# Kernel tuning notes

Measured on AMD Instinct MI355X. Metric: run time of the kernel, lower is better.

## Reference

```python
import jax, jax.numpy as jnp
from jax import lax

D_MODEL = 1024
BATCH = 2
SEQ = 8192
DEPTH = 1
DEC_BATCH = 32
DEC_SEQ = 16

CHUNK = 64
N_META = 16
NORM_EPS = 1e-6
RW_HEADS = 16
RW_HEAD_DIM = 64
RW_WIDTH = RW_HEADS * RW_HEAD_DIM
RW_DECAY_RANK = 64
RW_A_RANK = 64
RW_SHIFT_WIDTH = 3 * RW_WIDTH + RW_DECAY_RANK + RW_A_RANK
RW_GN_EPS = 64e-5
GD_HEADS = 8
GD_HEAD_DIM = 128
GD_WIDTH = GD_HEADS * GD_HEAD_DIM
GD_CONV = 4
GD_CONV_WIDTH = 3 * GD_WIDTH
N_BRANCH = 2
OFF_RW_SHIFT = 0
OFF_RW_GATE = OFF_RW_SHIFT + RW_SHIFT_WIDTH
OFF_GD_CONV = OFF_RW_GATE + RW_WIDTH
OFF_GD_BETA = OFF_GD_CONV + GD_CONV_WIDTH
OFF_GD_ALPHA = OFF_GD_BETA + GD_HEADS
OFF_GD_GATE = OFF_GD_ALPHA + GD_HEADS
OFF_MERGE = OFF_GD_GATE + GD_WIDTH
PROJ_WIDTH = OFF_MERGE + N_BRANCH * D_MODEL


def rmsnorm(x, gain, eps=NORM_EPS):
    xf = x.astype(jnp.float32)
    y = xf * lax.rsqrt(jnp.mean(xf * xf, axis=-1, keepdims=True) + eps)
    return (y * gain.astype(jnp.float32)).astype(x.dtype)


def l2norm(x, eps=1e-6):
    return x * lax.rsqrt(jnp.sum(x * x, axis=-1, keepdims=True) + eps)


def _heads(t, n_heads):
    return t.reshape(t.shape[:-1] + (n_heads, -1))


def rwkv7_branch(xs, gate, S0, p):
    B, T, _ = xs.shape
    f32 = jnp.float32
    xs = xs.astype(f32)
    r, k, v, wl, al = jnp.split(xs, [RW_WIDTH, 2 * RW_WIDTH, 3 * RW_WIDTH, 3 * RW_WIDTH + RW_DECAY_RANK], axis=-1)
    w_log = -jax.nn.softplus(-(p['rw_w0'] + jnp.tanh(wl) @ p['rw_w2'])) - 0.5
    decay = jnp.exp(-jnp.exp(w_log))
    a = jax.nn.sigmoid(p['rw_a0'] + al @ p['rw_a2'])
    kk = l2norm(_heads(k * p['rw_k_k'], RW_HEADS))
    k = k * (1.0 + (a - 1.0) * p['rw_k_a'])
    r, k, v, decay, a = (_heads(t, RW_HEADS) for t in (r, k, v, decay, a))

    def step(S, inp):
        r_t, w_t, k_t, v_t, a_t, b_t = inp
        sa = jnp.einsum('bhvk,bhk->bhv', S, a_t)
        S = S * w_t[:, :, None, :] + sa[..., None] * b_t[:, :, None, :] + v_t[..., None] * k_t[:, :, None, :]
        return S, jnp.einsum('bhvk,bhk->bhv', S, r_t)

    time_major = lambda t: jnp.moveaxis(t, 1, 0)
    S, y = lax.scan(step, S0.astype(f32), tuple(time_major(t) for t in (r, decay, k, v, -kk, kk * a)))
    y = jnp.moveaxis(y, 0, 1)
    mean = jnp.mean(y, axis=-1, keepdims=True)
    var = jnp.mean(jnp.square(y - mean), axis=-1, keepdims=True)
    y = ((y - mean) * lax.rsqrt(var + RW_GN_EPS)).reshape(B, T, RW_WIDTH) * p['rw_ln_w'] + p['rw_ln_b']
    bonus = jnp.sum(r * k * p['rw_r_k'], axis=-1, keepdims=True) * v
    y = (y + bonus.reshape(B, T, RW_WIDTH)) * jax.nn.silu(gate.astype(f32))
    return y, S


def gdn_chunk(S, inp):
    q, k, v, g, beta = inp
    L = q.shape[1]
    q, k, v = (jnp.swapaxes(t, 1, 2) for t in (q, k, v))
    g, beta = jnp.swapaxes(g, 1, 2), jnp.swapaxes(beta, 1, 2)
    G = jnp.cumsum(g, axis=-1)
    idx = jnp.arange(L)
    incl = idx[:, None] >= idx[None, :]
    strict = idx[:, None] > idx[None, :]
    decay = jnp.exp(jnp.where(incl, G[..., :, None] - G[..., None, :], -jnp.inf))
    kk = jnp.einsum('bhik,bhjk->bhij', k, k)
    A = jnp.eye(L, dtype=jnp.float32) + jnp.where(strict, beta[..., :, None] * decay * kk, 0.0)
    rhs = jnp.concatenate([(beta * jnp.exp(G))[..., None] * k, beta[..., None] * v], axis=-1)
    sol = lax.linalg.triangular_solve(A, rhs, left_side=True, lower=True, unit_diagonal=True)
    W, U = sol[..., :GD_HEAD_DIM], sol[..., GD_HEAD_DIM:]
    delta = U - jnp.einsum('bhik,bhkv->bhiv', W, S)
    qk = jnp.einsum('bhik,bhjk->bhij', q, k) * decay
    o = jnp.exp(G)[..., None] * jnp.einsum('bhik,bhkv->bhiv', q, S) + jnp.einsum('bhij,bhjv->bhiv', qk, delta)
    G_last = G[..., -1:]
    S_new = jnp.exp(G_last)[..., None] * S + jnp.einsum('bhjk,bhjv->bhkv', k * jnp.exp(G_last - G)[..., None], delta)
    return S_new, jnp.swapaxes(o, 1, 2)


def gdn_sequence(S, q, k, v, g, beta, n_lead):
    B = q.shape[0]
    outs = []
    if n_lead:
        S, o = gdn_chunk(S, tuple(t[:, :n_lead] for t in (q, k, v, g, beta)))
        outs.append(o)
    rest = [t[:, n_lead:] for t in (q, k, v, g, beta)]
    T = rest[0].shape[1]
    L = min(CHUNK, T)
    n = T // L
    to_blocks = lambda t: jnp.moveaxis(t.reshape((B, n, L) + t.shape[2:]), 1, 0)
    S, o = lax.scan(gdn_chunk, S, tuple(to_blocks(t) for t in rest))
    outs.append(jnp.moveaxis(o, 0, 1).reshape((B, T) + o.shape[3:]))
    return jnp.concatenate(outs, axis=1), S


def gdn_branch(conv_in, conv_prev, beta_logit, alpha_logit, gate, S0, n_lead, p):
    B, T, _ = conv_in.shape
    f32 = jnp.float32
    xp = jnp.concatenate([conv_prev.astype(conv_in.dtype), conv_in], axis=1)
    w = p['gd_conv_w']
    conv = sum(w[i] * xp[:, i:i + T] for i in range(GD_CONV))
    conv_new = xp[:, T:]
    act = jax.nn.silu(conv.astype(f32))
    q, k, v = (_heads(t, GD_HEADS) for t in jnp.split(act, 3, axis=-1))
    q = l2norm(q) * GD_HEAD_DIM ** -0.5
    k = l2norm(k)
    beta = jax.nn.sigmoid(beta_logit.astype(f32))
    g = -jnp.exp(p['gd_a_log'].astype(f32)) * jax.nn.softplus(alpha_logit.astype(f32) + p['gd_dt_bias'])
    o, S = gdn_sequence(S0.astype(f32), q, k, v, g, beta, n_lead)
    o = rmsnorm(o, p['gd_norm_w']).reshape(B, T, GD_WIDTH) * jax.nn.silu(gate.astype(f32))
    return o, conv_new, S


def trunk_layer(h, n_lead, shift_prev, conv_prev, s_rw, s_gd, p):
    B, T, _ = h.shape
    xn = rmsnorm(h, p['norm_pre'])
    proj = xn @ p['w_in']
    ps = proj[..., OFF_RW_SHIFT:OFF_RW_GATE]
    prev = jnp.concatenate([shift_prev[:, None, :].astype(ps.dtype), ps[:, :-1]], axis=1)
    xs = ps + p['rw_mu'] * (prev - ps)
    y_rw, s_rw_new = rwkv7_branch(xs, proj[..., OFF_RW_GATE:OFF_GD_CONV], s_rw, p)
    y_gd, conv_new, s_gd_new = gdn_branch(proj[..., OFF_GD_CONV:OFF_GD_BETA], conv_prev,
                                          proj[..., OFF_GD_BETA:OFF_GD_ALPHA], proj[..., OFF_GD_ALPHA:OFF_GD_GATE],
                                          proj[..., OFF_GD_GATE:OFF_MERGE], s_gd, n_lead, p)
    gates = jax.nn.sigmoid(proj[..., OFF_MERGE:].astype(jnp.float32)).reshape(B, T, N_BRANCH, D_MODEL)
    merged = gates[..., 0, :] * (y_rw @ p['w_out_a']) + gates[..., 1, :] * (y_gd @ p['w_out_b'])
    out = (merged @ p['w_out']).astype(h.dtype)
    h = h + rmsnorm(out, p['norm_post'])
    dt = h.dtype
    return h, (ps[:, -1].astype(dt), s_rw_new.astype(dt), conv_new.astype(dt), s_gd_new.astype(dt))


def setup_inputs(seed: int = 0) -> dict:
    key = jax.random.key(seed)
    ks = iter(jax.random.split(key, 32))
    nrm = lambda shape, s: jax.random.normal(next(ks), shape, jnp.float32) * s
    unif = lambda shape, lo, hi: jax.random.uniform(next(ks), shape, jnp.float32, lo, hi)
    Ly = (DEPTH,)
    return {
        'x_prompt': nrm((BATCH, SEQ, D_MODEL), 1.0),
        'x_sample': nrm((DEC_BATCH, DEC_SEQ, D_MODEL), 1.0),
        'state_rwkv_shift': nrm(Ly + (DEC_BATCH, RW_SHIFT_WIDTH), 1.0),
        'state_rwkv_wkv': nrm(Ly + (DEC_BATCH, RW_HEADS, RW_HEAD_DIM, RW_HEAD_DIM), 0.3),
        'state_gdn_conv': nrm(Ly + (DEC_BATCH, GD_CONV - 1, GD_CONV_WIDTH), 1.0),
        'state_gdn_ssm': nrm(Ly + (DEC_BATCH, GD_HEADS, GD_HEAD_DIM, GD_HEAD_DIM), 0.1),
        'meta_tokens': nrm((N_META, D_MODEL), 1.0),
        'norm_pre': 1.0 + nrm(Ly + (D_MODEL,), 0.05),
        'w_in': nrm(Ly + (D_MODEL, PROJ_WIDTH), D_MODEL ** -0.5),
        'rw_mu': unif(Ly + (RW_SHIFT_WIDTH,), 0.0, 1.0),
        'rw_w0': nrm(Ly + (RW_WIDTH,), 0.5),
        'rw_w2': nrm(Ly + (RW_DECAY_RANK, RW_WIDTH), RW_DECAY_RANK ** -0.5),
        'rw_a0': nrm(Ly + (RW_WIDTH,), 0.5),
        'rw_a2': nrm(Ly + (RW_A_RANK, RW_WIDTH), RW_A_RANK ** -0.5),
        'rw_k_k': 0.85 + nrm(Ly + (RW_WIDTH,), 0.05),
        'rw_k_a': 1.0 + nrm(Ly + (RW_WIDTH,), 0.05),
        'rw_r_k': nrm(Ly + (RW_HEADS, RW_HEAD_DIM), 0.1),
        'rw_ln_w': 1.0 + nrm(Ly + (RW_WIDTH,), 0.05),
        'rw_ln_b': nrm(Ly + (RW_WIDTH,), 0.02),
        'gd_conv_w': nrm(Ly + (GD_CONV, GD_CONV_WIDTH), GD_CONV ** -0.5),
        'gd_a_log': jnp.log(unif(Ly + (GD_HEADS,), 1.0, 8.0)),
        'gd_dt_bias': nrm(Ly + (GD_HEADS,), 0.5) - 2.0,
        'gd_norm_w': 1.0 + nrm(Ly + (GD_HEAD_DIM,), 0.05),
        'w_out_a': nrm(Ly + (RW_WIDTH, D_MODEL), RW_WIDTH ** -0.5),
        'w_out_b': nrm(Ly + (GD_WIDTH, D_MODEL), GD_WIDTH ** -0.5),
        'w_out': nrm(Ly + (D_MODEL, D_MODEL), D_MODEL ** -0.5),
        'norm_post': 1.0 + nrm(Ly + (D_MODEL,), 0.05),
    }


def reference(x_prompt, x_sample, state_rwkv_shift, state_rwkv_wkv, state_gdn_conv, state_gdn_ssm,
              meta_tokens, norm_pre, w_in, rw_mu, rw_w0, rw_w2, rw_a0, rw_a2, rw_k_k, rw_k_a, rw_r_k,
              rw_ln_w, rw_ln_b, gd_conv_w, gd_a_log, gd_dt_bias, gd_norm_w, w_out_a, w_out_b, w_out, norm_post):
    Bp = x_prompt.shape[0]
    dtp = x_prompt.dtype
    meta = jnp.broadcast_to(meta_tokens.astype(dtp)[None], (Bp, N_META, D_MODEL))
    hp = jnp.concatenate([meta, x_prompt], axis=1)
    hs = x_sample
# ... rest of the reference not shown
```

## Files before the change

### kernel.hip

```cpp
#include <hip/hip_runtime.h>
#include <hip/hip_cooperative_groups.h>
#include <stdint.h>
#include <stdio.h>
namespace cg = cooperative_groups;

typedef unsigned short bf16_t;
typedef _Float16 f16;
using bf16x8 = __attribute__((ext_vector_type(8))) short;
using f32x4 = __attribute__((ext_vector_type(4))) float;
using u32x4 = __attribute__((ext_vector_type(4))) unsigned int;
using f32x16 = __attribute__((ext_vector_type(16))) float;
using f16x2 = __attribute__((ext_vector_type(2))) _Float16;
using f16x4 = __attribute__((ext_vector_type(4))) _Float16;
using f16x8 = __attribute__((ext_vector_type(8))) _Float16;

#define DM 1024
#define PW 10384
#define VW 10496
#define PJW 6400
#define GTW 4096
#define NSEG 16
#define TS 512
#define M0 1568
#define MP0 1664
// ... 78 lines not shown
constexpr size_t OW_WtIn = OW_sync + 16384;
constexpr size_t OW_WtA = OW_WtIn + al256((size_t)VW * DM * 2);
constexpr size_t OW_WtB = OW_WtA + al256((size_t)DM * DM * 2);
constexpr size_t OW_WtO = OW_WtB + al256((size_t)DM * DM * 2);
constexpr size_t OW_XN = OW_WtO + al256((size_t)DM * DM * 2);
constexpr size_t OW_PJA = OW_XN + al256((size_t)MP0 * DM * 2);
constexpr size_t OW_YA = OW_PJA + al256((size_t)MP0 * PJW * 2);
constexpr size_t OW_YB = OW_YA + al256((size_t)2 * MP0 * DM * 2);
constexpr size_t OW_MG = OW_YB + al256((size_t)2 * MP0 * DM * 2);
constexpr size_t OW_OUTB = OW_MG + al256((size_t)MP0 * DM * 2);
constexpr size_t OW_TMP = OW_OUTB + al256((size_t)2 * MP0 * DM * 4);
constexpr size_t OW_GT = OW_TMP + al256((size_t)2 * MP0 * DM * 4);
constexpr size_t OW_RWS = OW_GT + al256((size_t)GT_ROWS * GTW * 2);
constexpr size_t OW_GDS = OW_RWS + al256((size_t)SLOT_ROWS * RWS_ROWB);
constexpr size_t OW_RWB = OW_GDS + al256((size_t)SLOT_ROWS * GDS_ROWB + 256);
constexpr size_t OW_YRW = OW_RWB + al256((size_t)SLOT_ROWS * 16 * 4);
constexpr size_t OW_OGD = OW_YRW + al256((size_t)SLOT_ROWS * DM * 4);
constexpr size_t OW_CSH = OW_OGD + al256((size_t)SLOT_ROWS * DM * 4);
constexpr size_t OW_CCV = OW_CSH + al256((size_t)2 * 2 * 3200 * 4);
constexpr size_t OW_END = OW_CCV + al256((size_t)2 * 2 * 3 * 3072 * 4);


__device__ __forceinline__ bf16_t f2bf(float f) {
  uint32_t u = __float_as_uint(f);
  u += 0x7fffu + ((u >> 16) & 1u);
  return (bf16_t)(u >> 16);
}
__device__ __forceinline__ float bf2f(bf16_t h) { return __uint_as_float(((uint32_t)h) << 16); }
__device__ __forceinline__ uint32_t pack2(float a, float b) { return (uint32_t)f2bf(a) | ((uint32_t)f2bf(b) << 16); }
__device__ __forceinline__ float sigmoidf_(float x) { return 1.0f / (1.0f + __expf(-x)); }
__device__ __forceinline__ float siluf_(float x) { return x / (1.0f + __expf(-x)); }
__device__ __forceinline__ float softplusf_(float x) { return fmaxf(x, 0.0f) + log1pf(__expf(-fabsf(x))); }

__device__ __forceinline__ int tid_l() { int t = threadIdx.x; asm volatile("" : "+v"(t)); return t; }
#define LAUNDER_PP asm volatile("" : "+s"(pp))
template <int CTRL>
__device__ __forceinline__ float dppf(float x) {
  return __builtin_bit_cast(float, __builtin_amdgcn_update_dpp(0, __builtin_bit_cast(int, x), CTRL, 0xf, 0xf, true));
}
__device__ __forceinline__ float rowsum16(float x) {
  x += dppf<0xB1>(x);
  x += dppf<0x4E>(x);
  x += dppf<0x141>(x);
  x += dppf<0x140>(x);
  return x;
}
__device__ __forceinline__ float wavesum(float x) {
  x = rowsum16(x);
  x += __shfl_xor(x, 16);
  x += __shfl_xor(x, 32);
  return x;
}

#define SW_XCNT(j) (64 * (1 + (j)))
#define SW_XSUB(j) (64 * (9 + (j)))
#define SW_XGEN(j) (64 * (17 + (j)))
#define SW_TOP (64 * 25)
#define SW_TOPGEN (64 * 26)
#define SW_PRE (64 * 27)
#define SW_SCAN(s) (64 * (28 + (s)))
#define SYNC_BYTES 16384
__device__ __forceinline__ unsigned xb_ld(const unsigned* ptr) {
  return __hip_atomic_load(ptr, __ATOMIC_RELAXED, __HIP_MEMORY_SCOPE_AGENT);
}
__device__ __forceinline__ unsigned xb_add(unsigned* ptr, unsigned v) {
  return __hip_atomic_fetch_add(ptr, v, __ATOMIC_RELAXED, __HIP_MEMORY_SCOPE_AGENT);
}
__device__ __forceinline__ unsigned xcc_id() { return (unsigned)__builtin_amdgcn_s_getreg((3 << 11) | 20) & 0xFu; }
__device__ __forceinline__ void wait_ge(const unsigned* ptr, unsigned target) {
  if (threadIdx.x == 0) {
    while (xb_ld(ptr) < target) __builtin_amdgcn_s_sleep(8);
    __builtin_amdgcn_fence(__ATOMIC_ACQUIRE, "agent");
    asm volatile("s_waitcnt vmcnt(0)" ::: "memory");
  }
  __syncthreads();
}
__device__ __forceinline__ void signal_add(unsigned* ptr) {
  asm volatile("s_waitcnt vmcnt(0)" ::: "memory");
  __syncthreads();
  if (threadIdx.x == 0) {
    __builtin_amdgcn_fence(__ATOMIC_RELEASE, "agent");
    asm volatile("s_waitcnt vmcnt(0)" ::: "memory");
    xb_add(ptr, 1u);
  }
}
__device__ __forceinline__ void worker_barrier(unsigned* bar, const unsigned* lds_cfg) {
  asm volatile("s_waitcnt vmcnt(0)" ::: "memory");
  __syncthreads();
  if (threadIdx.x == 0) {
    const unsigned x = xcc_id() & 7u, nloc = lds_cfg[0], nx = lds_cfg[1];
    const unsigned old = xb_add(&bar[SW_XSUB(x)], 1u);
    const unsigned gen = old / nloc;
    if (old + 1u == (gen + 1u) * nloc) {
      __builtin_amdgcn_fence(__ATOMIC_RELEASE, "agent");
      asm volatile("s_waitcnt vmcnt(0)" ::: "memory");
      const unsigned og = xb_add(&bar[SW_TOP], 1u);
      const unsigned tg = og / nx;
      if (og + 1u == (tg + 1u) * nx) xb_add(&bar[SW_TOPGEN], 1u);
      else while (xb_ld(&bar[SW_TOPGEN]) == tg) __builtin_amdgcn_s_sleep(1);
      __builtin_amdgcn_fence(__ATOMIC_ACQUIRE, "agent");
      xb_add(&bar[SW_XGEN(x)], 1u);
      asm volatile("s_waitcnt vmcnt(0)" ::: "memory");
    } else {
      while (xb_ld(&bar[SW_XGEN(x)]) == gen) __builtin_amdgcn_s_sleep(1);
      __builtin_amdgcn_fence(__ATOMIC_ACQUIRE, "agent");
      asm volatile("s_waitcnt vmcnt(0)" ::: "memory");
    }
  }
  __syncthreads();
}

__device__ __forceinline__ void lds_barrier() {
  asm volatile("s_waitcnt lgkmcnt(0)" ::: "memory");
  __builtin_amdgcn_s_barrier();
  asm volatile("" ::: "memory");
}

__device__ __forceinline__ int seg_M(int seg) { return seg == 0 ? M0 : M1; }
__device__ __forceinline__ int seg_MP(int seg) { return seg == 0 ? MP0 : M1; }
__device__ __forceinline__ int slot_row0(int seg) { int s = seg % 3; return s == 0 ? 0 : MP0 + (s - 1) * M1; }
__device__ __forceinline__ int gt_row0(int seg) { int s = seg & 3; return s == 0 ? 0 : MP0 + (s - 1) * M1; }
__device__ __forceinline__ const float* row_src(PP pp, int seg, int r) {
  if (seg == 0) {
    if (r < 1056) {
      int b = r >= 528 ? 1 : 0, t = r - b * 528;
      if (t < 16) return p.meta + t * DM;
      return p.x_prompt + ((size_t)b * 8192 + (t - 16)) * DM;
    }
    return p.x_sample + (size_t)(r - 1056) * DM;
  }
  int b = r >> 9, t = r & 511;
  return p.x_prompt + ((size_t)b * 8192 + seg * TS + t) * DM;
}
__device__ __forceinline__ float* row_dst(PP pp, int seg, int r) {
  if (seg == 0) {
    if (r < 1056) {
      int b = r >= 528 ? 1 : 0, t = r - b * 528;
      if (t < 16) return nullptr;
      return (p.out + OO_y_prompt) + ((size_t)b * 8192 + (t - 16)) * DM;
    }
    return (p.out + OO_y_sample) + (size_t)(r - 1056) * DM;
  }
  int b = r >> 9, t = r & 511;
  return (p.out + OO_y_prompt) + ((size_t)b * 8192 + seg * TS + t) * DM;
}
__device__ __forceinline__ void row_seq(int seg, int r, int& seq, int& t, int& len) {
  if (seg == 0) {
    if (r < 528) { seq = 0; t = r; len = 528; }
    else if (r < 1056) { seq = 1; t = r - 528; len = 528; }
    else { seq = 2 + ((r - 1056) >> 4); t = (r - 1056) & 15; len = 16; }
  } else { seq = r >> 9; t = r & 511; len = TS; }
}

__device__ __forceinline__ int vcol_src(int n) {
  if (n < 3200) return n;
  if (n < 6288) return n + 1024;
  if (n < 6400) return -1;
  if (n < 7424) return n - 3200;
  return n - 112;
}
__device__ __forceinline__ void transpose_tile(const float* __restrict__ src, int ld, bool remap, bf16_t* __restrict__ dst, int k0, int n0,
                               float* tile  ) {
  int tid = tid_l();
  int i = tid >> 4, j = tid & 15;
  __syncthreads();
  int n = n0 + 4 * j;
  int sc = remap ? vcol_src(n) : n;
#pragma unroll
  for (int pass = 0; pass < 4; pass++) {
    int k = pass * 16 + i;
    float4 v = make_float4(0.f, 0.f, 0.f, 0.f);
    if (sc >= 0) v = *(const float4*)(src + (size_t)(k0 + k) * ld + sc);
    tile[k * 65 + 4 * j + 0] = v.x; tile[k * 65 + 4 * j + 1] = v.y; tile[k * 65 + 4 * j + 2] = v.z; tile[k * 65 + 4 * j + 3] = v.w;
  }
  __syncthreads();
  int nn = tid >> 2, kq = tid & 3;
  uint32_t o[8];
#pragma unroll
  for (int e = 0; e < 8; e++) o[e] = pack2(tile[(kq * 16 + 2 * e) * 65 + nn], tile[(kq * 16 + 2 * e + 1) * 65 + nn]);
  u32x4* d = (u32x4*)(dst + (size_t)(n0 + nn) * DM + k0 + kq * 16);
  d[0] = (u32x4){o[0], o[1], o[2], o[3]};
  d[1] = (u32x4){o[4], o[5], o[6], o[7]};
}
__device__ __forceinline__ void phase_weights(PP pp, int bid, int nb, char* smem) {
  LAUNDER_PP;
  float* tile = (float*)smem;
  const int nIn = 16 * (VW / 64);
  const int nSq = 16 * 16;
  for (int it = bid; it < nIn + 3 * nSq; it += nb) {
    if (it < nIn) {
      int kt = it & 15, nt = it >> 4;
      transpose_tile(p.w_in, PW, true, ((bf16_t*)(p.ws + OW_WtIn)), kt * 64, nt * 64, tile);
    } else {
      int j = it - nIn, w = j / nSq, r = j % nSq;
      int kt = r & 15, nt = r >> 4;
      const float* src = w == 0 ? p.w_out_a : (w == 1 ? p.w_out_b : p.w_out);
      bf16_t* dst = w == 0 ? ((bf16_t*)(p.ws + OW_WtA)) : (w == 1 ? ((bf16_t*)(p.ws + OW_WtB)) : ((bf16_t*)(p.ws + OW_WtO)));
      transpose_tile(src, DM, false, dst, kt * 64, nt * 64, tile);
    }
  }
}

__device__ __forceinline__ void xn_item(PP pp, int seg, int item) {
  LAUNDER_PP;
  int wave = tid_l() >> 6, lane = tid_l() & 63;
  int M = seg_M(seg);
  int r = item * 4 + wave;
  bf16_t* o = ((bf16_t*)(p.ws + OW_XN)) + (size_t)r * DM;
  if (r >= M) {
#pragma unroll
    for (int i = 0; i < 4; i++) *(uint2*)(o + (lane + 64 * i) * 4) = make_uint2(0u, 0u);
    return;
  }
  const float4* src = (const float4*)row_src(pp, seg, r);
  float4 v[4];
  float ss = 0.f;
#pragma unroll
  for (int i = 0; i < 4; i++) {
    v[i] = src[lane + 64 * i];
    ss += v[i].x * v[i].x + v[i].y * v[i].y + v[i].z * v[i].z + v[i].w * v[i].w;
  }
  ss = wavesum(ss);
  float rstd = rsqrtf(ss * (1.0f / DM) + 1e-6f);
#pragma unroll
  for (int i = 0; i < 4; i++) {
    float4 g = ((const float4*)p.norm_pre)[lane + 64 * i];
    *(uint2*)(o + (lane + 64 * i) * 4) =
        make_uint2(pack2(v[i].x * rstd * g.x, v[i].y * rstd * g.y), pack2(v[i].z * rstd * g.z, v[i].w * rstd * g.w));
  }
}

__device__ __forceinline__ void norm_item(PP pp, int seg, int item) {
  LAUNDER_PP;
  int wave = tid_l() >> 6, lane = tid_l() & 63;
  int r = item * 4 + wave;
  float* dst = row_dst(pp, seg, r);
  if (!dst) return;
  const float4* h = (const float4*)row_src(pp, seg, r);
  const float4* o = (const float4*)(((float*)(p.ws + OW_OUTB)) + ((size_t)(seg & 1) * MP0 + r) * DM);
  float4 v[4];
  float ss = 0.f;
#pragma unroll
  for (int i = 0; i < 4; i++) {
    v[i] = o[lane + 64 * i];
    ss += v[i].x * v[i].x + v[i].y * v[i].y + v[i].z * v[i].z + v[i].w * v[i].w;
  }
  ss = wavesum(ss);
  float rstd = rsqrtf(ss * (1.0f / DM) + 1e-6f);
#pragma unroll
  for (int i = 0; i < 4; i++) {
    float4 g = ((const float4*)p.norm_post)[lane + 64 * i];
    float4 hh = h[lane + 64 * i];
    ((float4*)dst)[lane + 64 * i] =
        make_float4(hh.x + v[i].x * rstd * g.x, hh.y + v[i].y * rstd * g.y, hh.z + v[i].z * rstd * g.z, hh.w + v[i].w * rstd * g.w);
  }
}

__device__ __forceinline__ void merge_item(PP pp, int item) {
  LAUNDER_PP;
  const int tid = tid_l();
  const int wave = tid >> 6, lane = tid & 63;
  const int r = item * 4 + wave;
  const float4* t1 = (const float4*)((const float*)(p.ws + OW_TMP) + (size_t)r * DM);
  const float4* t2 = (const float4*)((const float*)(p.ws + OW_TMP) + ((size_t)MP0 + r) * DM);
  bf16_t* o = (bf16_t*)(p.ws + OW_MG) + (size_t)r * DM;
#pragma unroll
  for (int i = 0; i < 4; i++) {
    float4 a = t1[lane + 64 * i], b = t2[lane + 64 * i];
    *(uint2*)(o + (lane + 64 * i) * 4) = make_uint2(pack2(a.x + b.x, a.y + b.y), pack2(a.z + b.z, a.w + b.w));
  }
}

#define LDT 32
template <int MODE>
__device__ __forceinline__ void gemm_tile(PP pp, int seg, int tm, int tn, char* smem) {
  LAUNDER_PP;
  const int tid = tid_l(), lane = tid & 63, wid = tid >> 6;
  const int wr = wid >> 1, wc = wid & 1, l31 = lane & 31, lh = lane >> 5;
  const int lrow = tid >> 2, lkc = tid & 3;
  const int m0 = tm * 128, n0 = tn * 128;
  bf16_t* GTs = ((bf16_t*)(p.ws + OW_GT)) + (size_t)gt_row0(seg) * GTW;
  f32x16 acc[2][2];
#pragma unroll
  for (int a = 0; a < 2; a++)
#pragma unroll
    for (int b = 0; b < 2; b++)
#pragma unroll
      for (int e = 0; e < 16; e++) acc[a][b][e] = 0.f;
  {
    const bf16_t* A = (MODE == 0) ? (const bf16_t*)(p.ws + OW_XN)
                    : (MODE == 1) ? (const bf16_t*)(p.ws + OW_YA) + (size_t)(seg & 1) * MP0 * DM
                    : (MODE == 3) ? (const bf16_t*)(p.ws + OW_YB) + (size_t)(seg & 1) * MP0 * DM
                                  : (const bf16_t*)(p.ws + OW_MG);
    const bf16_t* Bt = (const bf16_t*)(p.ws + (MODE == 0 ? OW_WtIn : (MODE == 1 ? OW_WtA : (MODE == 3 ? OW_WtB : OW_WtO))));
    u32x4 ra[2], rb[2];
    const bf16_t* gA = A + (size_t)(m0 + lrow) * DM + lkc * 8;
    const bf16_t* gB = Bt + (size_t)(n0 + lrow) * DM + lkc * 8;
    const int wofs = lrow * 64 + ((lkc ^ ((lrow >> 2) & 3)) << 4);
    const int sw = (l31 >> 2) & 3;
    const int rofs0 = l31 * 64 + (((0 + lh) ^ sw) << 4);
    const int rofs1 = l31 * 64 + (((2 + lh) ^ sw) << 4);
    __syncthreads();
#pragma unroll
    for (int i = 0; i < 2; i++) {
      ra[i] = *(const u32x4*)(gA + (size_t)i * 64 * DM);
      rb[i] = *(const u32x4*)(gB + (size_t)i * 64 * DM);
    }
#pragma unroll
    for (int i = 0; i < 2; i++) {
      *(u32x4*)(smem + wofs + i * 4096) = ra[i];
      *(u32x4*)(smem + 8192 + wofs + i * 4096) = rb[i];
    }
#pragma unroll
    for (int i = 0; i < 2; i++) {
      ra[i] = *(const u32x4*)(gA + (size_t)i * 64 * DM + 32);
      rb[i] = *(const u32x4*)(gB + (size_t)i * 64 * DM + 32);
    }
    lds_barrier();
#pragma unroll 1
    for (int kt = 0; kt < 32; kt++) {
      const char* cA = smem + (kt & 1) * 16384 + wr * 4096;
      const char* cB = smem + (kt & 1) * 16384 + 8192 + wc * 4096;
      const bf16x8 x00 = *(const bf16x8*)(cA + rofs0), x01 = *(const bf16x8*)(cA + 2048 + rofs0);
      const bf16x8 w00 = *(const bf16x8*)(cB + rofs0), w01 = *(const bf16x8*)(cB + 2048 + rofs0);
      const bf16x8 x10 = *(const bf16x8*)(cA + rofs1), x11 = *(const bf16x8*)(cA + 2048 + rofs1);
      const bf16x8 w10 = *(const bf16x8*)(cB + rofs1), w11 = *(const bf16x8*)(cB + 2048 + rofs1);
      asm volatile("" ::: "memory");
      acc[0][0] = __builtin_amdgcn_mfma_f32_32x32x16_bf16(w00, x00, acc[0][0], 0, 0, 0);
      acc[0][1] = __builtin_amdgcn_mfma_f32_32x32x16_bf16(w00, x01, acc[0][1], 0, 0, 0);
      acc[1][0] = __builtin_amdgcn_mfma_f32_32x32x16_bf16(w01, x00, acc[1][0], 0, 0, 0);
      acc[1][1] = __builtin_amdgcn_mfma_f32_32x32x16_bf16(w01, x01, acc[1][1], 0, 0, 0);
      acc[0][0] = __builtin_amdgcn_mfma_f32_32x32x16_bf16(w10, x10, acc[0][0], 0, 0, 0);
      acc[0][1] = __builtin_amdgcn_mfma_f32_32x32x16_bf16(w10, x11, acc[0][1], 0, 0, 0);
      acc[1][0] = __builtin_amdgcn_mfma_f32_32x32x16_bf16(w11, x10, acc[1][0], 0, 0, 0);
      acc[1][1] = __builtin_amdgcn_mfma_f32_32x32x16_bf16(w11, x11, acc[1][1], 0, 0, 0);
      if (kt + 1 < 32) {
        char* nx = smem + ((kt + 1) & 1) * 16384;
#pragma unroll
        for (int i = 0; i < 2; i++) {
          *(u32x4*)(nx + wofs + i * 4096) = ra[i];
          *(u32x4*)(nx + 8192 + wofs + i * 4096) = rb[i];
        }
        if (kt + 2 < 32) {
#pragma unroll
          for (int i = 0; i < 2; i++) {
            ra[i] = *(const u32x4*)(gA + (size_t)i * 64 * DM + (kt + 2) * 32);
            rb[i] = *(const u32x4*)(gB + (size_t)i * 64 * DM + (kt + 2) * 32);
          }
        }
      }
      lds_barrier();
    }
  }
  float* OUTBp = (MODE == 2) ? (float*)(p.ws + OW_OUTB) + (size_t)(seg & 1) * MP0 * DM
                             : (float*)(p.ws + OW_TMP) + (size_t)(MODE == 3 ? 1 : 0) * MP0 * DM;
#pragma unroll
  for (int ni = 0; ni < 2; ni++)
#pragma unroll
    for (int mi = 0; mi < 2; mi++)
#pragma unroll
      for (int g = 0; g < 4; g++) {
        const int m = m0 + wr * 64 + mi * 32 + l31;
        const int n = n0 + wc * 64 + ni * 32 + 8 * g + 4 * lh;
        const float c0 = acc[ni][mi][4 * g], c1 = acc[ni][mi][4 * g + 1], c2 = acc[ni][mi][4 * g + 2], c3 = acc[ni][mi][4 * g + 3];
        if (MODE == 0) {
          uint2 o = make_uint2(pack2(c0, c1), pack2(c2, c3));
          if (tn < PJW / 128) *(uint2*)(((bf16_t*)(p.ws + OW_PJA)) + (size_t)m * PJW + n) = o;
          else *(uint2*)(GTs + (size_t)m * GTW + (n - PJW)) = o;
        } else if (MODE == 1 || MODE == 3) {
          uint2 ga = *(const uint2*)(GTs + (size_t)m * GTW + (MODE == 1 ? G_MA : G_MB) + n);
          *(float4*)(OUTBp + (size_t)m * DM + n) =
              make_float4(sigmoidf_(bf2f(ga.x & 0xffff)) * c0, sigmoidf_(bf2f(ga.x >> 16)) * c1,
                          sigmoidf_(bf2f(ga.y & 0xffff)) * c2, sigmoidf_(bf2f(ga.y >> 16)) * c3);
        } else {
          *(float4*)(OUTBp + (size_t)m * DM + n) = make_float4(c0, c1, c2, c3);
        }
      }
}

__device__ __forceinline__ void rw_prepass_item(PP pp, int seg, int grp, int slab, char* smem) {
  LAUNDER_PP;
  float* lwa = (float*)smem;
  const int tid = tid_l();
  const int r0 = grp * 8;
  int seq, t0, len;
  row_seq(seg, r0, seq, t0, len);
  const bool prompt = seq < 2;
  const float* prev0 = nullptr;
  if (t0 == 0) {
    if (seg == 0) prev0 = prompt ? nullptr : p.st_shift + (size_t)(seq - 2) * 3200;
    else prev0 = ((float*)(p.ws + OW_CSH)) + ((size_t)(seg & 1) * 2 + seq) * 3200;
  }
  __syncthreads();
  {
    const int j = tid & 127;
    const float mu = p.rw_mu[3072 + j];
#pragma unroll
    for (int i = 0; i < 4; i++) {
      int tok = (tid >> 7) + 2 * i;
      int row = r0 + tok;
      float ps = bf2f(((bf16_t*)(p.ws + OW_PJA))[(size_t)row * PJW + 3072 + j]);
      float pv;
      if (tok == 0 && t0 == 0) pv = prev0 ? prev0[3072 + j] : 0.f;
      else pv = bf2f(((bf16_t*)(p.ws + OW_PJA))[(size_t)(row - 1) * PJW + 3072 + j]);
      float xs = ps + mu * (pv - ps);
      lwa[tok * 128 + j] = j < 64 ? tanhf(xs) : xs;
      if (slab == 0 && t0 + tok == len - 1) {
        if (prompt) {
          ((float*)(p.ws + OW_CSH))[((size_t)((seg + 1) & 1) * 2 + seq) * 3200 + 3072 + j] = ps;
          if (seg == NSEG - 1) (p.out + OO_p_shift)[(size_t)seq * 3200 + 3072 + j] = ps;
        } else {
          (p.out + OO_s_shift)[(size_t)(seq - 2) * 3200 + 3072 + j] = ps;
        }
      }
    }
  }
  __syncthreads();
  const int c = slab * 256 + tid;
  float dw[8], da[8];
  {
    const float w0 = p.rw_w0[c], a0 = p.rw_a0[c];
#pragma unroll
    for (int t = 0; t < 8; t++) { dw[t] = w0; da[t] = a0; }
  }
  for (int j = 0; j < 64; j += 4) {
    float w2v[4], a2v[4];
#pragma unroll
    for (int e = 0; e < 4; e++) {
      w2v[e] = p.rw_w2[(size_t)(j + e) * DM + c];
      a2v[e] = p.rw_a2[(size_t)(j + e) * DM + c];
    }
#pragma unroll
    for (int t = 0; t < 8; t++) {
      float4 lw = *(const float4*)(lwa + t * 128 + j);
      float4 la = *(const float4*)(lwa + t * 128 + 64 + j);
      dw[t] += lw.x * w2v[0] + lw.y * w2v[1] + lw.z * w2v[2] + lw.w * w2v[3];
      da[t] += la.x * a2v[0] + la.y * a2v[1] + la.z * a2v[2] + la.w * a2v[3];
    }
  }
  const float mur = p.rw_mu[c], muk = p.rw_mu[1024 + c], muv = p.rw_mu[2048 + c];
  const float kk_w = p.rw_k_k[c], ka_w = p.rw_k_a[c], rk_w = p.rw_r_k[c];
  float pr, pk, pv;
  if (t0 == 0) {
    pr = prev0 ? prev0[c] : 0.f; pk = prev0 ? prev0[1024 + c] : 0.f; pv = prev0 ? prev0[2048 + c] : 0.f;
  } else {
    const bf16_t* q = ((bf16_t*)(p.ws + OW_PJA)) + (size_t)(r0 - 1) * PJW;
    pr = bf2f(q[c]); pk = bf2f(q[1024 + c]); pv = bf2f(q[2048 + c]);
  }
  const int head = c >> 6, e = c & 63;
  const int srow0 = slot_row0(seg);
  char* rws = ((char*)(p.ws + OW_RWS)) + ((size_t)(srow0 + r0) * 16 + head) * 1024;
  float* rwb = ((float*)(p.ws + OW_RWB)) + (size_t)(srow0 + r0) * 16 + head;
#pragma unroll
  for (int t = 0; t < 8; t++) {
    const int row = r0 + t;
    const bf16_t* q = ((bf16_t*)(p.ws + OW_PJA)) + (size_t)row * PJW;
    float cr = bf2f(q[c]), ck = bf2f(q[1024 + c]), cv = bf2f(q[2048 + c]);
    float xr = cr + mur * (pr - cr), xk = ck + muk * (pk - ck), xv = cv + muv * (pv - cv);
    pr = cr; pk = ck; pv = cv;
    float w_log = -softplusf_(-dw[t]) - 0.5f;
    float decay = __expf(-__expf(w_log));
    float a = sigmoidf_(da[t]);
    float kkr = xk * kk_w;
    float ss = wavesum(kkr * kkr);
    float kk = kkr * rsqrtf(ss + 1e-6f);
    float k2 = xk * (1.0f + (a - 1.0f) * ka_w);
    float bon = wavesum(xr * k2 * rk_w);
    char* o = rws + (size_t)t * RWS_ROWB;
    ((f16*)o)[e] = (f16)xr;
    ((f16*)(o + 128))[e] = (f16)k2;
    ((f16*)(o + 256))[e] = (f16)(-kk);
    ((f16*)(o + 384))[e] = (f16)(kk * a);
    ((float*)(o + 512))[e] = decay;
    ((float*)(o + 768))[e] = xv;
    if ((tid & 63) == 0) rwb[(size_t)t * 16] = bon;
    if (t0 + t == len - 1) {
      if (prompt) {
        float* cs = ((float*)(p.ws + OW_CSH)) + ((size_t)((seg + 1) & 1) * 2 + seq) * 3200;
        cs[c] = cr; cs[1024 + c] = ck; cs[2048 + c] = cv;
        if (seg == NSEG - 1) {
          float* ps = (p.out + OO_p_shift) + (size_t)seq * 3200;
          ps[c] = cr; ps[1024 + c] = ck; ps[2048 + c] = cv;
        }
      } else {
        float* ps = (p.out + OO_s_shift) + (size_t)(seq - 2) * 3200;
        ps[c] = cr; ps[1024 + c] = ck; ps[2048 + c] = cv;
      }
    }
  }
}

__device__ __forceinline__ void gd_prepass_item(PP pp, int seg, int grp, int slab) {
  LAUNDER_PP;
  const int tid = tid_l();
  const int r0 = grp * 16;
  int seq, t0, len;
  row_seq(seg, r0, seq, t0, len);
  const bool prompt = seq < 2;
  const int c = slab * 512 + 2 * tid;
  const int kind = slab >> 1;
// ... 204 lines not shown
  o1 = fmix_lo(qw[3], s[6], o1);
  o0 = fmix_hi(qw[1], s[3], o0);
  o1 = fmix_hi(qw[3], s[7], o1);
  return rowsum16(o0 + o1);
}
__device__ __forceinline__ void gd_scan_run(const char* __restrict__ gsrc  , int len, float (&s)[8],
                            float* __restrict__ oo  , int q, int cl, char* smem) {
  const int tid = tid_l();
  const int nch = len >> 4;
  u32x4 st[4];
  int lt[4], lo[4];
#pragma unroll
  for (int i = 0; i < 4; i++) {
    int id = tid + 256 * i;
    if (id > 783) id = 783;
    lt[i] = id / 49;
    lo[i] = (id % 49) * 16;
  }
#pragma unroll
  for (int i = 0; i < 4; i++) st[i] = *(const u32x4*)(gsrc + (size_t)lt[i] * GDS_ROWB + lo[i]);
  __syncthreads();
#pragma unroll
  for (int i = 0; i < 4; i++) *(u32x4*)(smem + lt[i] * GDS_HB + lo[i]) = st[i];
  u32x4 st2[4];
#pragma unroll
  for (int i = 0; i < 4; i++) st2[i] = st[i];
  if (nch > 1) {
#pragma unroll
    for (int i = 0; i < 4; i++) st[i] = *(const u32x4*)(gsrc + (size_t)(16 + lt[i]) * GDS_ROWB + lo[i]);
  }
  if (nch > 2) {
#pragma unroll
    for (int i = 0; i < 4; i++) st2[i] = *(const u32x4*)(gsrc + (size_t)(32 + lt[i]) * GDS_ROWB + lo[i]);
  }
  __syncthreads();
  for (int c = 0; c < nch; c++) {
    const char* L = smem + (c & 1) * 16384;
    float okeep = 0.f;
    GdOps oa = gd_ld(L, q, cl);
#pragma unroll 1
    for (int t = 0; t < 16; t += 2) {
      const GdOps ob = gd_ld(L + (t + 1) * GDS_HB, q, cl);
      asm volatile("" ::: "memory");
      const float ya = gd_step(oa, s);
      okeep = (q == t) ? ya : okeep;
      oa = gd_ld(L + ((t + 2) & 15) * GDS_HB, q, cl);
      asm volatile("" ::: "memory");
      const float yb = gd_step(ob, s);
      okeep = (q == t + 1) ? yb : okeep;
    }
    oo[(size_t)(c * 16 + q) * DM] = okeep;
    if (c + 1 < nch) {
      char* Ln = smem + ((c + 1) & 1) * 16384;
#pragma unroll
      for (int i = 0; i < 4; i++) *(u32x4*)(Ln + lt[i] * GDS_HB + lo[i]) = st[i];
#pragma unroll
      for (int i = 0; i < 4; i++) st[i] = st2[i];
      if (c + 3 < nch) {
#pragma unroll
        for (int i = 0; i < 4; i++) st2[i] = *(const u32x4*)(gsrc + (size_t)((c + 3) * 16 + lt[i]) * GDS_ROWB + lo[i]);
      }
    }
    lds_barrier();
  }
}

__device__ __forceinline__ void sample_scan_task(PP pp, int task, char* smem) {
  LAUNDER_PP;
  const int sj = task >> 7, j = task & 127, kind = j >> 6, jj = j & 63;
  const int tid = tid_l(), q = tid & 15;
  const int row0 = 1056 + sj * 16;
  if (kind == 0) {
    const int head = jj >> 2, v = (jj & 3) * 16 + (tid >> 4);
    const float* sin = p.st_wkv + ((size_t)sj * 16 + head) * 4096;
    float* sout = (p.out + OO_s_wkv) + ((size_t)sj * 16 + head) * 4096;
    float4 S = *(const float4*)(sin + v * 64 + 4 * q);
    rw_scan_run(((char*)(p.ws + OW_RWS)) + ((size_t)row0 * 16 + head) * 1024, 16, S, ((float*)(p.ws + OW_YRW)) + (size_t)row0 * DM + head * 64 + v, q, v, smem);
    *(float4*)(sout + v * 64 + 4 * q) = S;
  } else {
    const int head = jj >> 3, cl = (jj & 7) * 16 + (tid >> 4);
    const float* sin = p.st_ssm + ((size_t)sj * 8 + head) * 16384;
    float* sout = (p.out + OO_s_ssm) + ((size_t)sj * 8 + head) * 16384;
    float s[8];
#pragma unroll
    for (int i = 0; i < 8; i++) s[i] = sin[(size_t)(8 * q + i) * 128 + cl];
    gd_scan_run(((char*)(p.ws + OW_GDS)) + ((size_t)row0 * 8 + head) * GDS_HB, 16, s, ((float*)(p.ws + OW_OGD)) + (size_t)row0 * DM + head * 128 + cl, q, cl, smem);
#pragma unroll
    for (int i = 0; i < 8; i++) sout[(size_t)(8 * q + i) * 128 + cl] = s[i];
  }
}

__device__ __forceinline__ void scan_block_rw(PP pp, int j, char* smem) {
  LAUNDER_PP;
  const int seq = j >> 6, jj = j & 63;
  const int tid = tid_l(), q = tid & 15;
  const int head = jj >> 2, v = (jj & 3) * 16 + (tid >> 4);
  float4 S = make_float4(0.f, 0.f, 0.f, 0.f);
  for (int seg = 0; seg < NSEG; seg++) {
    wait_ge(((unsigned int*)(p.ws + OW_sync)) + SW_PRE, seg + 1);
    const int len = seg == 0 ? 528 : TS;
    const int row0 = slot_row0(seg) + (seg == 0 ? seq * 528 : seq * TS);
    rw_scan_run(((char*)(p.ws + OW_RWS)) + ((size_t)row0 * 16 + head) * 1024, len, S,
                ((float*)(p.ws + OW_YRW)) + (size_t)row0 * DM + head * 64 + v, q, v, smem);
    signal_add(((unsigned int*)(p.ws + OW_sync)) + SW_SCAN(seg));
  }
  {
    const int tid2 = tid_l(), q2 = tid2 & 15, v2 = (jj & 3) * 16 + (tid2 >> 4);
    *(float4*)((p.out + OO_p_wkv) + ((size_t)seq * 16 + head) * 4096 + v2 * 64 + 4 * q2) = S;
  }
}
__device__ __forceinline__ void scan_block_gd(PP pp, int j, char* smem) {
  LAUNDER_PP;
  const int seq = j >> 6, jj = j & 63;
  const int tid = tid_l(), q = tid & 15;
  const int head = jj >> 3, cl = (jj & 7) * 16 + (tid >> 4);
  float s[8];
#pragma unroll
  for (int i = 0; i < 8; i++) s[i] = 0.f;
  for (int seg = 0; seg < NSEG; seg++) {
    wait_ge(((unsigned int*)(p.ws + OW_sync)) + SW_PRE, seg + 1);
    const int len = seg == 0 ? 528 : TS;
    const int row0 = slot_row0(seg) + (seg == 0 ? seq * 528 : seq * TS);
    gd_scan_run(((char*)(p.ws + OW_GDS)) + ((size_t)row0 * 8 + head) * GDS_HB, len, s,
                ((float*)(p.ws + OW_OGD)) + (size_t)row0 * DM + head * 128 + cl, q, cl, smem);
    signal_add(((unsigned int*)(p.ws + OW_sync)) + SW_SCAN(seg));
  }
  {
    const int tid2 = tid_l(), q2 = tid2 & 15, cl2 = (jj & 7) * 16 + (tid2 >> 4);
    float* sout = (p.out + OO_p_ssm) + ((size_t)seq * 8 + head) * 16384;
#pragma unroll
    for (int i = 0; i < 8; i++) sout[(size_t)(8 * q2 + i) * 128 + cl2] = s[i];
  }
}

__device__ __forceinline__ void post_item(PP pp, int seg, int row) {
  LAUNDER_PP;
  const int tid = tid_l(), c4 = tid * 4;
  const int srow = slot_row0(seg) + row;
  const bf16_t* gt = ((bf16_t*)(p.ws + OW_GT)) + (size_t)(gt_row0(seg) + row) * GTW;
  {
    float4 y = *(const float4*)(((float*)(p.ws + OW_YRW)) + (size_t)srow * DM + c4);
    float mean = rowsum16(y.x + y.y + y.z + y.w) * (1.0f / 64.0f);
    float dx = y.x - mean, dy = y.y - mean, dz = y.z - mean, dw = y.w - mean;
    float var = rowsum16(dx * dx + dy * dy + dz * dz + dw * dw) * (1.0f / 64.0f);
    float rs = rsqrtf(var + 64e-5f);
    float4 lw = *(const float4*)(p.rw_ln_w + c4), lb = *(const float4*)(p.rw_ln_b + c4);
    float bon = ((float*)(p.ws + OW_RWB))[(size_t)srow * 16 + (tid >> 4)];
    float4 v = *(const float4*)(((char*)(p.ws + OW_RWS)) + ((size_t)srow * 16 + (tid >> 4)) * 1024 + 768 + (tid & 15) * 16);
    uint2 g = *(const uint2*)(gt + G_RW + c4);
    float o0 = (dx * rs * lw.x + lb.x + bon * v.x) * siluf_(bf2f(g.x & 0xffff));
    float o1 = (dy * rs * lw.y + lb.y + bon * v.y) * siluf_(bf2f(g.x >> 16));
    float o2 = (dz * rs * lw.z + lb.z + bon * v.z) * siluf_(bf2f(g.y & 0xffff));
    float o3 = (dw * rs * lw.w + lb.w + bon * v.w) * siluf_(bf2f(g.y >> 16));
    *(uint2*)(((bf16_t*)(p.ws + OW_YA)) + ((size_t)(seg & 1) * MP0 + row) * DM + c4) = make_uint2(pack2(o0, o1), pack2(o2, o3));
  }
  {
    float4 o = *(const float4*)(((float*)(p.ws + OW_OGD)) + (size_t)srow * DM + c4);
    float ss = rowsum16(o.x * o.x + o.y * o.y + o.z * o.z + o.w * o.w);
    ss += __shfl_xor(ss, 16);
    float rs = rsqrtf(ss * (1.0f / 128.0f) + 1e-6f);
    float4 nw = *(const float4*)(p.gd_norm_w + (c4 & 127));
    uint2 g = *(const uint2*)(gt + G_GD + c4);
    float o0 = o.x * rs * nw.x * siluf_(bf2f(g.x & 0xffff));
    float o1 = o.y * rs * nw.y * siluf_(bf2f(g.x >> 16));
    float o2 = o.z * rs * nw.z * siluf_(bf2f(g.y & 0xffff));
    float o3 = o.w * rs * nw.w * siluf_(bf2f(g.y >> 16));
    *(uint2*)(((bf16_t*)(p.ws + OW_YB)) + ((size_t)(seg & 1) * MP0 + row) * DM + c4) = make_uint2(pack2(o0, o1), pack2(o2, o3));
  }
}

#define SMEM_BYTES (32768 + 16)

__global__ void __launch_bounds__(256, 4) k_mega(Params p_arg) {
  PP pp = (PP)__builtin_amdgcn_kernarg_segment_ptr();
  __shared__ __attribute__((aligned(16))) char smem[SMEM_BYTES];
  cg::grid_group grid = cg::this_grid();
  const int bid = blockIdx.x, nb = gridDim.x;
  unsigned* sync = (unsigned*)(p.ws + OW_sync);
  const unsigned xcc = xcc_id() & 7u;
  if (bid >= NSCAN && threadIdx.x == 0) xb_add(&sync[SW_XCNT(xcc)], 1u);
  phase_weights(pp, bid, nb, smem);
  for (int it = bid; it < seg_MP(0) / 4; it += nb) xn_item(pp, 0, it);
  grid.sync();
  if (bid < NSCAN) {
    __builtin_amdgcn_s_setprio(3);
    if (bid < 128) scan_block_rw(pp, bid, smem);
    else scan_block_gd(pp, bid - 128, smem);
    return;
  }
  const int w = bid - NSCAN, NW = nb - NSCAN;
  unsigned* cfg = (unsigned*)(smem + 32768);
  if (threadIdx.x == 0) {
    unsigned mine = 0, nx = 0;
#pragma unroll
    for (unsigned j = 0; j < 8; j++) { unsigned c = xb_ld(&sync[SW_XCNT(j)]); nx += c > 0u ? 1u : 0u; mine = (j == xcc) ? c : mine; }
    cfg[0] = mine > 0u ? mine : 1u;
    cfg[1] = nx > 0u ? nx : 1u;
  }
  __syncthreads();
  for (int i = 0; i < NSEG + 5; i++) {
    const int sm = i - 4, snn = i - 5, sj = i - 3, so = i - 4, sp = i - 2;
    const bool front = i < NSEG;
    const bool mrg = sm >= 0 && sm < NSEG, nrm = snn >= 0 && snn < NSEG, back = sj >= 0 && sj < NSEG, outv = so >= 0 && so < NSEG,
               pst = sp >= 0 && sp < NSEG;
    {
      const int tmF = front ? seg_MP(i) / 128 : 1;
      const int nF = front ? tmF * (VW / 128) : 0;
      const int nM = mrg ? seg_MP(sm) / 4 : 0;
      const int nN = nrm ? seg_M(snn) / 4 : 0;
      if ((NW & 7) == 0) {
        const int x = w & 7, per = NW >> 3;
        const int ncol = front ? ((VW / 128 - x + 7) >> 3) : 0;
        for (int j = w >> 3; j < tmF * ncol; j += per) gemm_tile<0>(pp, i, j % tmF, x + 8 * (j / tmF), smem);
        for (int it = w; it < nM + nN; it += NW) {
          if (it < nM) merge_item(pp, it);
          else norm_item(pp, snn, it - nM);
        }
      } else {
        for (int it = w; it < nF + nM + nN; it += NW) {
          int t = it;
          if (t < nF) { gemm_tile<0>(pp, i, t % tmF, t / tmF, smem); continue; }
          t -= nF;
          if (t < nM) { merge_item(pp, t); continue; }
          t -= nM;
          norm_item(pp, snn, t);
        }
      }
      if (i == 1) {
        for (int it = w; it < 32 * 128; it += NW) sample_scan_task(pp, it, smem);
      }
    }
    worker_barrier((unsigned*)(p.ws + OW_sync), (const unsigned*)(smem + 32768));
    {
      const int nB = back ? (seg_MP(sj) / 128) * 8 : 0;
      const int nO = outv ? (seg_MP(so) / 128) * 8 : 0;
      const int nHeavy = 2 * nB + nO;
      const int nHeavyW = nHeavy < NW / 2 ? nHeavy : NW / 2;
      const int NL = NW - nHeavyW;
      const int ngrp = front ? seg_M(i) / 16 : 0;
      const int nRW = ngrp * 8, nGD = ngrp * 6;
      const int nX = (i + 1 < NSEG) ? seg_MP(i + 1) / 4 : 0;
      const int tot = nRW + nGD + nX;
      if (w >= NL) {
        for (int it = w - NL; it < nHeavy; it += nHeavyW) {
          int t = it;
          if (t < nB) { gemm_tile<1>(pp, sj, t >> 3, t & 7, smem); continue; }
          t -= nB;
          if (t < nB) { gemm_tile<3>(pp, sj, t >> 3, t & 7, smem); continue; }
          t -= nB;
          gemm_tile<2>(pp, so, t >> 3, t & 7, smem);
        }
      } else {
        for (int it = w; it < tot; it += NL) {
          int t = it;
          if (t < nRW) { rw_prepass_item(pp, i, t >> 2, t & 3, smem); continue; }
          t -= nRW;
          if (t < nGD) { gd_prepass_item(pp, i, t / 6, t % 6); continue; }
          t -= nGD;
          xn_item(pp, i + 1, t);
        }
      }
      if (pst) {
        wait_ge((unsigned*)(p.ws + OW_sync) + SW_SCAN(sp), NSCAN);
        const int n = seg_M(sp);
        for (int it = w; it < n; it += NW) post_item(pp, sp, it);
      }
    }
    worker_barrier((unsigned*)(p.ws + OW_sync), (const unsigned*)(smem + 32768));
    if (front && w == 0 && threadIdx.x == 0)
      __hip_atomic_store((unsigned*)(p.ws + OW_sync) + SW_PRE, (unsigned)(i + 1), __ATOMIC_RELAXED, __HIP_MEMORY_SCOPE_AGENT);
  }
}

static inline size_t align_up(size_t x) { return (x + 255) & ~(size_t)255; }

#undef p
extern "C" void kernel_launch(void* const* d_in, const int* in_sizes, int n_in, void* d_out, int out_size, void* d_ws,
                              size_t ws_size, hipStream_t stream) {
  Params p{};
  const float* const* in = (const float* const*)d_in;
  p.x_prompt = in[0]; p.x_sample = in[1]; p.st_shift = in[2]; p.st_wkv = in[3]; p.st_conv = in[4]; p.st_ssm = in[5];
  p.meta = in[6]; p.norm_pre = in[7]; p.w_in = in[8]; p.rw_mu = in[9]; p.rw_w0 = in[10]; p.rw_w2 = in[11];
  p.rw_a0 = in[12]; p.rw_a2 = in[13]; p.rw_k_k = in[14]; p.rw_k_a = in[15]; p.rw_r_k = in[16]; p.rw_ln_w = in[17];
  p.rw_ln_b = in[18]; p.gd_conv_w = in[19]; p.gd_a_log = in[20]; p.gd_dt_bias = in[21]; p.gd_norm_w = in[22];
  p.w_out_a = in[23]; p.w_out_b = in[24]; p.w_out = in[25]; p.norm_post = in[26];
  p.out = (float*)d_out;
  p.ws = (char*)d_ws;
  if (OW_END > ws_size) { fprintf(stderr, "workspace too small: need %zu have %zu\n", (size_t)OW_END, ws_size); return; }

  static int grid_blocks = 0;
  if (!grid_blocks) {
    int dev = 0, cus = 0, per_cu = 0;
    (void)hipGetDevice(&dev);
    (void)hipDeviceGetAttribute(&cus, hipDeviceAttributeMultiprocessorCount, dev);
    (void)hipOccupancyMaxActiveBlocksPerMultiprocessor(&per_cu, k_mega, 256, 0);
    if (per_cu > 4) per_cu = 4;
    grid_blocks = cus * per_cu;
  }
  (void)hipMemsetAsync(p.ws + OW_sync, 0, 16384, stream);
  void* args[] = {&p};
  hipError_t e = hipLaunchCooperativeKernel((void*)k_mega, dim3(grid_blocks), dim3(256), args, 0, stream);
  if (e != hipSuccess) fprintf(stderr, "cooperative launch failed: %s (grid %d)\n", hipGetErrorString(e), grid_blocks);
}
```

Baseline: 2.697 ms.

## Store GEMM operands in 128x32 blocked tiles for contiguous tile loads

Adds a blocked layout (128-row by 32-column bf16 tiles laid out contiguously) for the transposed weights and for the xn, merge, ya and yb activation buffers. Every producer now writes through blk_off, and the GEMM loader indexes tiles with fixed strides, so each k-step's 128x32 operand tile is one contiguous 8 KB chunk instead of 128 rows strided by DM. The aim is better coalescing and fewer DRAM pages and TLB entries per tile load. The cost is scattered 8-byte writes in the producers, and any other reader of these buffers must also switch to the blocked layout.

New measurement: 2.616 ms. 3.0% less time.

```diff
diff --git a/kernel.hip b/kernel.hip
--- a/kernel.hip
+++ b/kernel.hip
@@ -254,6 +254,10 @@
   } else { seq = r >> 9; t = r & 511; len = TS; }
 }
 
+__device__ __forceinline__ size_t blk_off(int row, int k) {
+  return ((size_t)((row >> 7) * 32 + (k >> 5)) * 128 + (row & 127)) * 32 + (k & 31);
+}
+
 __device__ __forceinline__ int vcol_src(int n) {
   if (n < 3200) return n;
   if (n < 6288) return n + 1024;
@@ -280,7 +284,7 @@
   uint32_t o[8];
 #pragma unroll
   for (int e = 0; e < 8; e++) o[e] = pack2(tile[(kq * 16 + 2 * e) * 65 + nn], tile[(kq * 16 + 2 * e + 1) * 65 + nn]);
-  u32x4* d = (u32x4*)(dst + (size_t)(n0 + nn) * DM + k0 + kq * 16);
+  u32x4* d = (u32x4*)(dst + blk_off(n0 + nn, k0 + kq * 16));
   d[0] = (u32x4){o[0], o[1], o[2], o[3]};
   d[1] = (u32x4){o[4], o[5], o[6], o[7]};
 }
@@ -308,10 +312,10 @@
   int wave = tid_l() >> 6, lane = tid_l() & 63;
   int M = seg_M(seg);
   int r = item * 4 + wave;
-  bf16_t* o = ((bf16_t*)(p.ws + OW_XN)) + (size_t)r * DM;
+  bf16_t* o = ((bf16_t*)(p.ws + OW_XN));
   if (r >= M) {
 #pragma unroll
-    for (int i = 0; i < 4; i++) *(uint2*)(o + (lane + 64 * i) * 4) = make_uint2(0u, 0u);
+    for (int i = 0; i < 4; i++) *(uint2*)(o + blk_off(r, (lane + 64 * i) * 4)) = make_uint2(0u, 0u);
     return;
   }
   const float4* src = (const float4*)row_src(pp, seg, r);
@@ -327,7 +331,7 @@
 #pragma unroll
   for (int i = 0; i < 4; i++) {
     float4 g = ((const float4*)p.norm_pre)[lane + 64 * i];
-    *(uint2*)(o + (lane + 64 * i) * 4) =
+    *(uint2*)(o + blk_off(r, (lane + 64 * i) * 4)) =
         make_uint2(pack2(v[i].x * rstd * g.x, v[i].y * rstd * g.y), pack2(v[i].z * rstd * g.z, v[i].w * rstd * g.w));
   }
 }
@@ -365,11 +369,11 @@
   const int r = item * 4 + wave;
   const float4* t1 = (const float4*)((const float*)(p.ws + OW_TMP) + (size_t)r * DM);
   const float4* t2 = (const float4*)((const float*)(p.ws + OW_TMP) + ((size_t)MP0 + r) * DM);
-  bf16_t* o = (bf16_t*)(p.ws + OW_MG) + (size_t)r * DM;
+  bf16_t* o = (bf16_t*)(p.ws + OW_MG);
 #pragma unroll
   for (int i = 0; i < 4; i++) {
     float4 a = t1[lane + 64 * i], b = t2[lane + 64 * i];
-    *(uint2*)(o + (lane + 64 * i) * 4) = make_uint2(pack2(a.x + b.x, a.y + b.y), pack2(a.z + b.z, a.w + b.w));
+    *(uint2*)(o + blk_off(r, (lane + 64 * i) * 4)) = make_uint2(pack2(a.x + b.x, a.y + b.y), pack2(a.z + b.z, a.w + b.w));
   }
 }
 
@@ -396,8 +400,8 @@
                                   : (const bf16_t*)(p.ws + OW_MG);
     const bf16_t* Bt = (const bf16_t*)(p.ws + (MODE == 0 ? OW_WtIn : (MODE == 1 ? OW_WtA : (MODE == 3 ? OW_WtB : OW_WtO))));
     u32x4 ra[2], rb[2];
-    const bf16_t* gA = A + (size_t)(m0 + lrow) * DM + lkc * 8;
-    const bf16_t* gB = Bt + (size_t)(n0 + lrow) * DM + lkc * 8;
+    const bf16_t* gA = A + ((size_t)(tm * 32) * 128 + lrow) * 32 + lkc * 8;
+    const bf16_t* gB = Bt + ((size_t)(tn * 32) * 128 + lrow) * 32 + lkc * 8;
     const int wofs = lrow * 64 + ((lkc ^ ((lrow >> 2) & 3)) << 4);
     const int sw = (l31 >> 2) & 3;
     const int rofs0 = l31 * 64 + (((0 + lh) ^ sw) << 4);
@@ -405,8 +409,8 @@
     __syncthreads();
 #pragma unroll
     for (int i = 0; i < 2; i++) {
-      ra[i] = *(const u32x4*)(gA + (size_t)i * 64 * DM);
-      rb[i] = *(const u32x4*)(gB + (size_t)i * 64 * DM);
+      ra[i] = *(const u32x4*)(gA + (size_t)i * 2048);
+      rb[i] = *(const u32x4*)(gB + (size_t)i * 2048);
     }
 #pragma unroll
     for (int i = 0; i < 2; i++) {
@@ -415,8 +419,8 @@
     }
 #pragma unroll
     for (int i = 0; i < 2; i++) {
-      ra[i] = *(const u32x4*)(gA + (size_t)i * 64 * DM + 32);
-      rb[i] = *(const u32x4*)(gB + (size_t)i * 64 * DM + 32);
+      ra[i] = *(const u32x4*)(gA + (size_t)i * 2048 + 4096);
+      rb[i] = *(const u32x4*)(gB + (size_t)i * 2048 + 4096);
     }
     lds_barrier();
 #pragma unroll 1
@@ -446,8 +450,8 @@
         if (kt + 2 < 32) {
 #pragma unroll
           for (int i = 0; i < 2; i++) {
-            ra[i] = *(const u32x4*)(gA + (size_t)i * 64 * DM + (kt + 2) * 32);
-            rb[i] = *(const u32x4*)(gB + (size_t)i * 64 * DM + (kt + 2) * 32);
+            ra[i] = *(const u32x4*)(gA + (size_t)i * 2048 + (size_t)(kt + 2) * 4096);
+            rb[i] = *(const u32x4*)(gB + (size_t)i * 2048 + (size_t)(kt + 2) * 4096);
           }
         }
       }
@@ -958,7 +962,7 @@
     float o1 = (dy * rs * lw.y + lb.y + bon * v.y) * siluf_(bf2f(g.x >> 16));
     float o2 = (dz * rs * lw.z + lb.z + bon * v.z) * siluf_(bf2f(g.y & 0xffff));
     float o3 = (dw * rs * lw.w + lb.w + bon * v.w) * siluf_(bf2f(g.y >> 16));
-    *(uint2*)(((bf16_t*)(p.ws + OW_YA)) + ((size_t)(seg & 1) * MP0 + row) * DM + c4) = make_uint2(pack2(o0, o1), pack2(o2, o3));
+    *(uint2*)(((bf16_t*)(p.ws + OW_YA)) + (size_t)(seg & 1) * MP0 * DM + blk_off(row, c4)) = make_uint2(pack2(o0, o1), pack2(o2, o3));
   }
   {
     float4 o = *(const float4*)(((float*)(p.ws + OW_OGD)) + (size_t)srow * DM + c4);
@@ -971,7 +975,7 @@
     float o1 = o.y * rs * nw.y * siluf_(bf2f(g.x >> 16));
     float o2 = o.z * rs * nw.z * siluf_(bf2f(g.y & 0xffff));
     float o3 = o.w * rs * nw.w * siluf_(bf2f(g.y >> 16));
-    *(uint2*)(((bf16_t*)(p.ws + OW_YB)) + ((size_t)(seg & 1) * MP0 + row) * DM + c4) = make_uint2(pack2(o0, o1), pack2(o2, o3));
+    *(uint2*)(((bf16_t*)(p.ws + OW_YB)) + (size_t)(seg & 1) * MP0 * DM + blk_off(row, c4)) = make_uint2(pack2(o0, o1), pack2(o2, o3));
   }
 }
 
```
